# Kernel optimization log

Measured on AMD Instinct MI355X. Metric: run time of the kernel, lower is better.

The kernel has to match this reference:

```python
"""Hybrid autoregressive decoder block with Hymba-style parallel head groups.

One layer: RMSNorm -> single combined input projection whose columns are split
between a GLA head group (gated linear attention with low-rank data-dependent
decay, chunked form, causal) and a short gated convolution group
(y = B * conv3(C * h), causal depthwise width-3), the two group outputs are
concatenated and mapped by one output projection, residual add, RMSNorm ->
squared-ReLU MLP, residual add. 16 learned meta tokens are prepended before the
first layer and dropped after the final RMSNorm.

Inputs:  x (BATCH, SEQ, D_MODEL) float32, meta_tokens (N_META, D_MODEL), per-layer
         parameters with a leading DEPTH axis, final norm gain (D_MODEL,).
Output:  (BATCH, SEQ, D_MODEL)
"""
import jax
import jax.numpy as jnp
from jax import lax

D_MODEL = 1024
BATCH = 8
SEQ = 2048
DEPTH = 1

N_META = 16
GLA_WIDTH = D_MODEL // 2
GLA_HEADS = 4
GLA_DV = GLA_WIDTH // GLA_HEADS
GLA_DK = GLA_DV // 2
GLA_QK = GLA_HEADS * GLA_DK
GATE_RANK = 16
GATE_NORM = 16.0
CHUNK = 64
SUB = 16
CONV_CH = D_MODEL - GLA_WIDTH
CONV_K = 3
D_FF = 4 * D_MODEL
EPS = 1e-6
PROJ_SIZES = (GLA_QK, GLA_QK, GLA_WIDTH, GLA_WIDTH, GATE_RANK, CONV_CH, CONV_CH, CONV_CH)
PROJ_WIDTH = 2 * GLA_QK + 2 * GLA_WIDTH + GATE_RANK + 3 * CONV_CH


def rms_norm(x, w):
    xf = x.astype(jnp.float32)
    y = xf * lax.rsqrt(jnp.mean(xf * xf, axis=-1, keepdims=True) + EPS)
    return (y * w.astype(jnp.float32)).astype(x.dtype)


def split_cols(p):
    outs = []
    start = 0
    for s in PROJ_SIZES:
        outs.append(p[..., start:start + s])
        start += s
    return outs


def gla_chunked(q, k, v, gk):
    """Causal gated linear attention, chunked form.
    q, k, gk: (B, Lp, H, dk); v: (B, Lp, H, dv); Lp multiple of CHUNK; float32.
    gk is the per-step log decay (<= 0). S_t = diag(exp(gk_t)) S_{t-1} + k_t^T v_t,
    o_t = q_t S_t. Returns (B, Lp, H, dv)."""
    Bsz, Lp, H, dk = q.shape
    dv = v.shape[-1]
    N = Lp // CHUNK
    S = CHUNK // SUB

    def blk(t):
        return t.reshape(Bsz, N, S, SUB, H, t.shape[-1]).transpose(0, 4, 1, 2, 3, 5)

    q, k, v, gk = blk(q), blk(k), blk(v), blk(gk)
    b = jnp.cumsum(gk.reshape(Bsz, H, N, CHUNK, dk), axis=3).reshape(Bsz, H, N, S, SUB, dk)

    b_end = b[..., -1, :]
    r = jnp.concatenate([jnp.zeros_like(b_end[:, :, :, :1]), b_end[:, :, :, :-1]], axis=3)
    q_r = q * jnp.exp(b - r[..., None, :])
    lower = jnp.arange(S)[:, None] > jnp.arange(S)[None, :]
    expo = r[:, :, :, :, None, None, :] - b[:, :, :, None, :, :, :]
    expo = jnp.where(lower[:, :, None, None], expo, -jnp.inf)
    k_rel = k[:, :, :, None] * jnp.exp(expo)
    a_off = jnp.einsum('bhnsid,bhnstjd->bhnsitj', q_r, k_rel)

    causal = jnp.tril(jnp.ones((SUB, SUB), dtype=bool))
    pair = b[..., :, None, :] - b[..., None, :, :]
    pair = jnp.where(causal[:, :, None], pair, -jnp.inf)
    a_diag = jnp.einsum('bhnsid,bhnsjd,bhnsijd->bhnsij', q, k, jnp.exp(pair))
    eye = jnp.eye(S, dtype=a_off.dtype)
    a = a_off + a_diag[..., None, :] * eye[:, None, :, None]
    a = a.reshape(Bsz, H, N, CHUNK, CHUNK)

    qc = q.reshape(Bsz, H, N, CHUNK, dk)
    kc = k.reshape(Bsz, H, N, CHUNK, dk)
    vc = v.reshape(Bsz, H, N, CHUNK, dv)
    bc = b.reshape(Bsz, H, N, CHUNK, dk)
    o_intra = jnp.einsum('bhnij,bhnjv->bhniv', a, vc)

    b_last = bc[..., -1, :]
    kv = jnp.einsum('bhncd,bhncv->bhndv', kc * jnp.exp(b_last[..., None, :] - bc), vc)

    def step(h, inp):
        decay, kv_n = inp
        return h * decay[..., None] + kv_n, h

    h0 = jnp.zeros((Bsz, H, dk, dv), dtype=q.dtype)
    _, h_prev = lax.scan(step, h0, (jnp.moveaxis(jnp.exp(b_last), 2, 0), jnp.moveaxis(kv, 2, 0)))
    h_prev = jnp.moveaxis(h_prev, 0, 2)
    o_inter = jnp.einsum('bhncd,bhndv->bhncv', qc * jnp.exp(bc), h_prev)

    o = o_intra + o_inter
    return o.transpose(0, 2, 3, 1, 4).reshape(Bsz, Lp, H, dv)


def gla_branch(q, k, v, g, gr, w_gate_up, b_gate, norm_w):
    """GLA head group. q,k: (B,L,GLA_QK); v,g: (B,L,GLA_WIDTH); gr: (B,L,GATE_RANK)."""
    Bsz, L, _ = q.shape
    f32 = jnp.float32
    qh = q.astype(f32).reshape(Bsz, L, GLA_HEADS, GLA_DK) * (GLA_DK ** -0.5)
    kh = k.astype(f32).reshape(Bsz, L, GLA_HEADS, GLA_DK)
    vh = v.astype(f32).reshape(Bsz, L, GLA_HEADS, GLA_DV)
    gk = jax.nn.log_sigmoid(gr.astype(f32) @ w_gate_up.astype(f32) + b_gate.astype(f32)) / GATE_NORM
    gk = gk.reshape(Bsz, L, GLA_HEADS, GLA_DK)
    front = (-N_META) % CHUNK
    back = (-(front + L)) % CHUNK

    def padf(t):
        return jnp.pad(t, ((0, 0), (front, back), (0, 0), (0, 0)))

    o = gla_chunked(padf(qh), padf(kh), padf(vh), padf(gk))[:, front:front + L]
    o = rms_norm(o, norm_w)
    o = o.reshape(Bsz, L, GLA_WIDTH) * jax.nn.silu(g.astype(f32))
    return o.astype(q.dtype)


def short_conv_branch(cb, cc, cx, conv_w):
    """y = B * conv_w3(C * h), causal depthwise convolution over positions. (B,L,CONV_CH)."""
    u = cc * cx
    y = lax.conv_general_dilated(
        u, conv_w[:, None, :].astype(u.dtype), window_strides=(1,),
        padding=[(CONV_K - 1, 0)], dimension_numbers=('NWC', 'WIO', 'NWC'),
        feature_group_count=CONV_CH)
    return cb * y


def setup_inputs(seed: int = 0) -> dict:
    key = jax.random.key(seed)
    ks = jax.random.split(key, 14)
    n = jax.random.normal
    return {
        'x': n(ks[0], (BATCH, SEQ, D_MODEL), jnp.float32),
        'meta_tokens': n(ks[1], (N_META, D_MODEL), jnp.float32),
        'norm_mix_w': 1.0 + 0.01 * n(ks[2], (DEPTH, D_MODEL), jnp.float32),
        'w_in': n(ks[3], (DEPTH, D_MODEL, PROJ_WIDTH), jnp.float32) * D_MODEL ** -0.5,
        'w_gate_up': n(ks[4], (DEPTH, GATE_RANK, GLA_QK), jnp.float32) * GATE_RANK ** -0.5,
        'b_gate': 0.1 * n(ks[5], (DEPTH, GLA_QK), jnp.float32),
        'gla_norm_w': 1.0 + 0.01 * n(ks[6], (DEPTH, GLA_DV), jnp.float32),
        'conv_w': n(ks[7], (DEPTH, CONV_K, CONV_CH), jnp.float32) * CONV_K ** -0.5,
        'w_out': n(ks[8], (DEPTH, D_MODEL, D_MODEL), jnp.float32) * D_MODEL ** -0.5,
        'norm_mlp_w': 1.0 + 0.01 * n(ks[9], (DEPTH, D_MODEL), jnp.float32),
        'w_up': n(ks[10], (DEPTH, D_MODEL, D_FF), jnp.float32) * D_MODEL ** -0.5,
        'w_down': n(ks[11], (DEPTH, D_FF, D_MODEL), jnp.float32) * D_FF ** -0.5,
        'norm_final_w': 1.0 + 0.01 * n(ks[12], (D_MODEL,), jnp.float32),
    }


def reference(x, meta_tokens, norm_mix_w, w_in, w_gate_up, b_gate, gla_norm_w, conv_w,
              w_out, norm_mlp_w, w_up, w_down, norm_final_w):
    Bsz = x.shape[0]
    meta = jnp.broadcast_to(meta_tokens.astype(x.dtype)[None], (Bsz, N_META, D_MODEL))
    h = jnp.concatenate([meta, x], axis=1)
    for layer in range(DEPTH):
        hn = rms_norm(h, norm_mix_w[layer])
        proj = hn @ w_in[layer]
        q, k, v, g, gr, cb, cc, cx = split_cols(proj)
        y_gla = gla_branch(q, k, v, g, gr, w_gate_up[layer], b_gate[layer], gla_norm_w[layer])
        y_conv = short_conv_branch(cb, cc, cx, conv_w[layer]).astype(h.dtype)
        mixed = jnp.concatenate([y_gla.astype(h.dtype), y_conv], axis=-1) @ w_out[layer]
        h = h + mixed
        hn = rms_norm(h, norm_mlp_w[layer])
        h = h + jnp.square(jax.nn.relu(hn @ w_up[layer])) @ w_down[layer]
    out = rms_norm(h, norm_final_w)
    return out[:, N_META:]
```

## Files before the change

### kernel.hip

```cpp
#include <hip/hip_runtime.h>
#include <hip/hip_cooperative_groups.h>
#include <cstdio>
#include <cstdint>
#include <cmath>
namespace cg = cooperative_groups;
namespace pg8 {
#define PG8_LAS __attribute__((address_space(3)))
typedef unsigned short bf16_t;
typedef short bf16x8 __attribute__((ext_vector_type(8)));
typedef float f32x4 __attribute__((ext_vector_type(4)));
typedef unsigned u32x4 __attribute__((ext_vector_type(4)));
constexpr int BM = 256, BK = 64, HALF = 128, HTB = HALF * BK * 2  , STAGE_BYTES = 8 * HTB, NXCD = 8, WGM = 8;

__host__ __device__ __forceinline__ int lds_byte(int r, int c) { const int st = (r >> 4) * 2 + (c >> 5), rr = r & 15, cc = c & 31, ob = rr * 64 + cc * 2; return st * 1024 + (ob ^ (((ob >> 9) & 1) << 5)); }
__host__ __device__ __forceinline__ void stage_rc(int b, int& R, int& C) { const int st = b / 1024, sb = b % 1024, swz = sb ^ (((sb >> 9) & 1) << 5); R = (st >> 1) * 16 + swz / 64; C = (st & 1) * 32 + (swz % 64) / 2; }
__host__ __device__ __forceinline__ int perm32(int rho) { const int n = rho >> 4, i = rho & 15; return 8 * (i >> 2) + 4 * n + (i & 3); }

struct Unit { int pm, pn; };
struct Gemm { const bf16_t* A; const bf16_t* Bt; int M, N, K; };

struct StaticOrder {
    int nM, nN, nwg, G, c;
    __host__ __device__ void init(int M, int N, int G_, int c_) { nM = M / BM; nN = N / BM; nwg = nM * nN; G = G_; c = c_; }
    __host__ __device__ bool next(int i, Unit& u) const {
// ... 112 lines not shown
            PG8_LDB(B0, 1, 0); PG8_LDB(B1, 1, 1); PG8_SCHED; PG8_LDA(At, 1, 0); PG8_STAGE(PG8_SA(0, 1), a2 + hstep, voffA);
            PG8_WAIT_V(8); PG8_WAIT_L(0); PG8_BAR; PG8_MMA(0, 0, At, B0); PG8_MMA(0, 1, At, B1); PG8_BAR; PG8_SCHED;
            PG8_LDA(At, 1, 1); PG8_STAGE(PG8_SB(1, 0), b3, voffB); PG8_STAGE(PG8_SB(1, 1), b3 + hstep, voffB); PG8_STAGE(PG8_SA(1, 0), a3, voffA);
            PG8_WAIT_V(8); PG8_WAIT_L(0); PG8_BAR; PG8_MMA(1, 0, At, B0); PG8_MMA(1, 1, At, B1); PG8_BAR; PG8_SCHED;
            } else {
            PG8_LDB(B0, 0, 0); PG8_SCHED; PG8_LDA(At, 0, 0); PG8_STAGE(PG8_SA(1, 1), a1 + hstep, voffA);
            PG8_WAIT_L(8); PG8_BAR; PG8_WAIT_L(0); PG8_MMA(0, 0, At, B0); PG8_BAR; PG8_SCHED;
            PG8_LDB(B1, 0, 1); PG8_STAGE(PG8_SB(0, 0), b2, voffB);
            PG8_BAR; PG8_WAIT_L(0); PG8_MMA(0, 1, At, B1); PG8_BAR;
            PG8_LDA(At, 0, 1); PG8_STAGE(PG8_SA(0, 0), a2, voffA);
            PG8_BAR; PG8_WAIT_L(0); PG8_MMA(1, 0, At, B0); PG8_BAR; PG8_SCHED;
            PG8_STAGE(PG8_SB(0, 1), b2 + hstep, voffB);
            PG8_WAIT_V(6); PG8_BAR; PG8_MMA(1, 1, At, B1); PG8_BAR;
            PG8_LDB(B0, 1, 0); PG8_SCHED; PG8_LDA(At, 1, 0); PG8_STAGE(PG8_SA(0, 1), a2 + hstep, voffA);
            PG8_WAIT_L(8); PG8_BAR; PG8_WAIT_L(0); PG8_MMA(0, 0, At, B0); PG8_BAR; PG8_SCHED;
            PG8_LDB(B1, 1, 1); PG8_STAGE(PG8_SB(1, 0), b3, voffB);
            PG8_BAR; PG8_WAIT_L(0); PG8_MMA(0, 1, At, B1); PG8_BAR;
            PG8_LDA(At, 1, 1); PG8_STAGE(PG8_SA(1, 0), a3, voffA);
            PG8_BAR; PG8_WAIT_L(0); PG8_MMA(1, 0, At, B0); PG8_BAR; PG8_SCHED;
            PG8_STAGE(PG8_SB(1, 1), b3 + hstep, voffB);
            PG8_WAIT_V(6); PG8_BAR; PG8_MMA(1, 1, At, B1); PG8_BAR;
            }
        }
        if constexpr (ALIGN_EPI) { if (wr == 0) PG8_BAR; }
        if constexpr (!Epi::AFTER_DRAIN) { E(acc, cur, wr, wc, fr, fq); S.done(cur); }
        if (!has_next) break;
#pragma unroll
        for (int a = 0; a < 2; ++a)
#pragma unroll
            for (int b = 0; b < 2; ++b)
#pragma unroll
                for (int m = 0; m < 4; ++m)
#pragma unroll
                    for (int n = 0; n < 2; ++n) acc[a][b][m][n] = (f32x4){0.f, 0.f, 0.f, 0.f};
        cur = nxt; cA = nA; cB = nB; ++ui;
        if constexpr (ALIGN_EPI) { if (wr == 1) PG8_BAR; }
    }
    PG8_WAIT_V(0);
    if constexpr (!ALIGN_EPI) { if (wr == 0) PG8_BAR; }
    PG8_BAR;
    if constexpr (Epi::AFTER_DRAIN) { E.fused(acc, cur, wr, wc, fr, fq, lds, wid, lane); S.done(cur); }
#undef PG8_SA
#undef PG8_SB
#undef PG8_STAGE
#undef PG8_LDA
#undef PG8_LDB
#undef PG8_MMA
#undef PG8_WAIT_V
#undef PG8_WAIT_L
#undef PG8_BAR
#undef PG8_SCHED
}
}

#ifndef PG8_SP2
#define PG8_SP2 true
#endif
#ifndef PG8_ALIGN
#define PG8_ALIGN true
#endif
#ifndef SKIPMASK
#define SKIPMASK 0
#endif
#ifndef REPMASK
#define REPMASK 0
#endif
#ifndef EXTRA_SYNCS
#define EXTRA_SYNCS 0
#endif
#ifndef ONE_LAUNCH
#define ONE_LAUNCH 1
#endif
constexpr int NB = 8, SEQ = 2048, D = 1024, FF = 4096, M = NB * SEQ;
constexpr int NMETA = 16, MR = M + NMETA;
constexpr int PW = 3088, NP = 3072;
constexpr int C_Q = 0, C_K = 256, C_V = 512, C_G = 1024, C_CB = 1536, C_CC = 2048, C_CX = 2560;
constexpr int SRC_GR = 1536;
constexpr float EPS = 1e-6f;
constexpr size_t MiB = 1u << 20;
constexpr size_t WS_SS1 = 0, WS_SS2 = 256 * 1024;
constexpr size_t WS_WIN = 1 * MiB, WS_WOUT = 7 * MiB, WS_WUP = 9 * MiB, WS_WDN = 17 * MiB;
constexpr size_t WS_GR = 25 * MiB;
constexpr size_t WS_AGG = 27 * MiB, WS_DG = 35 * MiB;
constexpr size_t WS_XN = 36 * MiB;
constexpr size_t WS_PROJ = 68 * MiB;
constexpr size_t WS_MIX = 166 * MiB;
constexpr size_t WS_HB = 68 * MiB;
constexpr size_t WS_BAR = 512 * 1024, BAR_BYTES = 16384;
constexpr int LDS_BYTES = 147456, MISC_OFF = LDS_BYTES - 64;
constexpr int NWAVES = 8, NTHR = 512;

#define LAS __attribute__((address_space(3)))
typedef unsigned short bf16;
typedef unsigned v4u __attribute__((ext_vector_type(4)));
typedef unsigned v2u __attribute__((ext_vector_type(2)));
typedef float f32x4 __attribute__((ext_vector_type(4)));
#define LDS_WAIT() asm volatile("s_waitcnt lgkmcnt(0)" ::: "memory")
__device__ __forceinline__ unsigned f2bf(float f) { unsigned u = __builtin_bit_cast(unsigned, f); return (u + 0x7fffu + ((u >> 16) & 1u)) >> 16; }
__device__ __forceinline__ unsigned pk2(float lo, float hi) { return f2bf(lo) | (f2bf(hi) << 16); }
__device__ __forceinline__ float bflo(unsigned u) { return __builtin_bit_cast(float, u << 16); }
__device__ __forceinline__ float bfhi(unsigned u) { return __builtin_bit_cast(float, u & 0xffff0000u); }
__device__ __forceinline__ void unpack8(v4u p, float (&o)[8]) { o[0] = bflo(p.x); o[1] = bfhi(p.x); o[2] = bflo(p.y); o[3] = bfhi(p.y); o[4] = bflo(p.z); o[5] = bfhi(p.z); o[6] = bflo(p.w); o[7] = bfhi(p.w); }
__device__ __forceinline__ float wave_sum(float v) {
#pragma unroll
    for (int o = 1; o < 64; o <<= 1) v += __shfl_xor(v, o);
    return v;
}

template <bool WB> struct EpiRes {
    static constexpr bool PERM = false, AFTER_DRAIN = true;
    const float* base; float* out; pg8::bf16_t* hb; float* ss;
    __device__ __forceinline__ void fused(pg8::f32x4 (&acc)[2][2][4][2], const pg8::Unit& u, int wr, int wc, int fr, int fq, LAS unsigned char* lds, int wid, int lane) const {
        LAS float* P = (LAS float*)lds;
        const int col0 = u.pn * 256 + wc * 32 + 4 * fq;
#pragma unroll
        for (int ai = 0; ai < 2; ++ai)
#pragma unroll
            for (int m = 0; m < 4; ++m) {
                const int r = ai * 128 + wr * 64 + m * 16 + fr; const size_t off = (size_t)(u.pm * 256 + r) * D + col0; float s = 0.f;
#pragma unroll
                for (int bj = 0; bj < 2; ++bj)
#pragma unroll
                    for (int n = 0; n < 2; ++n) {
                        const f32x4 bs = *(const f32x4*)(base + off + bj * 128 + n * 16); const f32x4 v = acc[ai][bj][m][n] + bs;
                        *(f32x4*)(out + off + bj * 128 + n * 16) = v; s += (v[0] * v[0] + v[1] * v[1]) + (v[2] * v[2] + v[3] * v[3]);
                        if (WB) { v2u w; w.x = pk2(v[0], v[1]); w.y = pk2(v[2], v[3]); *(v2u*)(hb + off + bj * 128 + n * 16) = w; }
                    }
                s += __shfl_xor(s, 16); s += __shfl_xor(s, 32);
                if (fq == 0) P[r * 4 + wc] = s;
                if (m & 1) asm volatile("" ::: "memory");
            }
        __syncthreads();
        const int tid = wid * 64 + lane;
        if (tid < 256) { const f32x4 p = *(const LAS f32x4*)(P + tid * 4); ss[(size_t)(u.pm * 256 + tid) * 4 + u.pn] = (p[0] + p[1]) + (p[2] + p[3]); }
    }
};
struct EpiUp {
    static constexpr bool PERM = true, AFTER_DRAIN = false;
    pg8::bf16_t* O; int ldc; const float* ss;
    __device__ __forceinline__ void operator()(const pg8::f32x4 (&acc)[2][2][4][2], const pg8::Unit& u, int wr, int wc, int fr, int fq) const {
        const int row0 = u.pm * 256 + wr * 64 + fr, col0 = u.pn * 256 + wc * 32 + 8 * fq;
#pragma unroll
        for (int ai = 0; ai < 2; ++ai)
#pragma unroll
            for (int m = 0; m < 4; ++m) {
                const int row = row0 + ai * 128 + m * 16; const f32x4 s4 = *(const f32x4*)(ss + (size_t)row * 4);
                const float rstd = __builtin_amdgcn_rsqf(((s4[0] + s4[1]) + (s4[2] + s4[3])) * (1.0f / D) + EPS);
                pg8::bf16_t* rowp = O + (size_t)row * ldc + col0;
#pragma unroll
                for (int bj = 0; bj < 2; ++bj) {
                    f32x4 v0 = acc[ai][bj][m][0] * rstd, v1 = acc[ai][bj][m][1] * rstd;
#pragma unroll
                    for (int e = 0; e < 4; ++e) { const float a = fmaxf(v0[e], 0.f), b = fmaxf(v1[e], 0.f); v0[e] = a * a; v1[e] = b * b; }
                    v4u w; w.x = pg8::cvt_pk_bf16(v0[0], v0[1]); w.y = pg8::cvt_pk_bf16(v0[2], v0[3]); w.z = pg8::cvt_pk_bf16(v1[0], v1[1]); w.w = pg8::cvt_pk_bf16(v1[2], v1[3]);
                    *(v4u*)(rowp + bj * 128) = w;
                }
            }
    }
};

#define RLX_AGENT __ATOMIC_RELAXED, __HIP_MEMORY_SCOPE_AGENT
#define XB_TMO      128
#define XB_XCNT(j)  (256  + 64 * (j))
#define XB_XSUB(j)  (1280 + 64 * (j))
#define XB_XGEN(j)  (2304 + 64 * (j))
#define XB_TOP      3328
#define XB_TOPGEN   3392
#define XCD_BAR_WORDS 3456
#define XB_SPIN_CAP (1u << 18)

__device__ __forceinline__ unsigned xb_ld(unsigned* p)              { return __hip_atomic_load(p, __ATOMIC_RELAXED, __HIP_MEMORY_SCOPE_AGENT); }
__device__ __forceinline__ unsigned xb_add(unsigned* p, unsigned v) { return __hip_atomic_fetch_add(p, v, __ATOMIC_RELAXED, __HIP_MEMORY_SCOPE_AGENT); }
__device__ __forceinline__ unsigned xb_xcc_id() { return (unsigned)__builtin_amdgcn_s_getreg((3 << 11) | 20) & 0xFu; }
#define XB_SPIN(cond, bar) do { unsigned _sp = 0; while (cond) { __builtin_amdgcn_s_sleep(1); \
    if ((++_sp & 255u) == 0u) { if (xb_ld(&(bar)[XB_TMO])) break; if (_sp > XB_SPIN_CAP) { atomicAdd(&(bar)[XB_TMO], 1u); break; } } } } while (0)

struct XcdBarrier {
    unsigned* bar; unsigned x;
    volatile LAS unsigned* st;
};

__device__ __forceinline__ XcdBarrier xcd_barrier_post(unsigned* bar, volatile LAS unsigned* st) {
    XcdBarrier b; b.bar = bar; b.x = xb_xcc_id(); b.st = st;
    if (threadIdx.x == 0) (void)xb_add(&bar[XB_XCNT(b.x)], 1u);
    return b;
}
__device__ __forceinline__ void xcd_barrier_complete(unsigned* bar, unsigned x, unsigned& nloc, unsigned& nx) {
    const unsigned G = gridDim.x * gridDim.y * gridDim.z;
    unsigned sum, cnt, mine, sp = 0u;
    for (;;) {
        sum = 0u; cnt = 0u; mine = 0u;
#pragma unroll
        for (unsigned j = 0; j < 16; ++j) { const unsigned c = xb_ld(&bar[XB_XCNT(j)]); sum += c; cnt += (c > 0u) ? 1u : 0u; mine = (j == x) ? c : mine; }
        if (sum == G) break;
        __builtin_amdgcn_s_sleep(1);
        if ((++sp & 255u) == 0u) { if (xb_ld(&bar[XB_TMO])) break; if (sp > XB_SPIN_CAP) { atomicAdd(&bar[XB_TMO], 1u); break; } }
    }
    nloc = mine > 0u ? mine : 1u; nx = cnt > 0u ? cnt : 1u;
}

__device__ __forceinline__ void xcd_barrier(const XcdBarrier& b) {
    asm volatile("s_waitcnt vmcnt(0)" ::: "memory");
    __syncthreads();
    if (threadIdx.x == 0) {
        unsigned* bar = b.bar;
        __builtin_amdgcn_s_waitcnt(0);
        unsigned nloc = b.st[0], nx = b.st[1];
        if (nloc == 0u) { xcd_barrier_complete(bar, b.x, nloc, nx); b.st[0] = nloc; b.st[1] = nx; }
        const unsigned old = xb_add(&bar[XB_XSUB(b.x)], 1u);
        const unsigned gen = old / nloc;
        if (old + 1u == (gen + 1u) * nloc) {
            __builtin_amdgcn_fence(__ATOMIC_RELEASE, "agent");
            asm volatile("s_waitcnt vmcnt(0)" ::: "memory");
            const unsigned og = xb_add(&bar[XB_TOP], 1u);
            const unsigned tg = og / nx;
            if (og + 1u == (tg + 1u) * nx) xb_add(&bar[XB_TOPGEN], 1u);
            else XB_SPIN(xb_ld(&bar[XB_TOPGEN]) == tg, bar);
            __builtin_amdgcn_fence(__ATOMIC_ACQUIRE, "agent");
            xb_add(&bar[XB_XGEN(b.x)], 1u);
            asm volatile("s_waitcnt vmcnt(0)" ::: "memory");
        } else {
            XB_SPIN(xb_ld(&bar[XB_XGEN(b.x)]) == gen, bar);
            __builtin_amdgcn_fence(__ATOMIC_ACQUIRE, "agent");
            asm volatile("s_waitcnt vmcnt(0)" ::: "memory");
        }
    }
    __syncthreads();
}

struct Args { const float* in[13]; float* out; unsigned char* ws; int ph_lo, ph_hi; };
struct Frame {
    LAS unsigned char* lds; int tid, lane, wave, G, bx;
    const float *x, *meta, *nmix, *win, *wgu, *bgate, *gnw, *convw, *wout, *nmlp, *wup, *wdn, *nfin; float* out;
    bf16 *WinT, *WoutT, *WupT, *WdnT, *XN, *PROJ, *MIX, *HB; float *GR, *AGG, *DG, *SS1, *SS2;
};

__device__ __forceinline__ void p0_transpose_item(const float* W, int ldw, int K, bf16* WT, int n0, int sc0, int k0, const float* kscale, float cscale, LAS float* scr, int lane) {
#pragma unroll 8
    for (int i = 0; i < 32; ++i) { const int kk = 2 * i + (lane >> 5); float s = cscale; if (kscale) s *= kscale[k0 + kk]; scr[kk * 33 + (lane & 31)] = W[(size_t)(k0 + kk) * ldw + sc0 + (lane & 31)] * s; }
    LDS_WAIT(); asm volatile("" ::: "memory");
    const int c = lane & 7;
#pragma unroll
    for (int j = 0; j < 4; ++j) { const int n = (lane >> 3) + 8 * j; const LAS float* s = scr + (8 * c) * 33 + n;
        v4u o; o.x = pk2(s[0 * 33], s[1 * 33]); o.y = pk2(s[2 * 33], s[3 * 33]); o.z = pk2(s[4 * 33], s[5 * 33]); o.w = pk2(s[6 * 33], s[7 * 33]);
        *(v4u*)(WT + (size_t)(n0 + n) * K + k0 + 8 * c) = o; }
    LDS_WAIT(); asm volatile("" ::: "memory");
}
__device__ __forceinline__ void p0_prologue(Frame& F) {
    const int tid = F.tid, lane = F.lane, wave = F.wave;
    if (F.bx < 28) {
        LAS float* xm = (LAS float*)F.lds;
        LAS float* red = xm + 16384;
#pragma unroll
        for (int rr = 0; rr < 2; ++rr) {
            const int r = 2 * wave + rr; const f32x4* xr = (const f32x4*)(F.meta + (size_t)r * D) + lane; const f32x4* nw = (const f32x4*)F.nmix + lane;
            f32x4 v[4]; float s = 0.f;
#pragma unroll
            for (int j = 0; j < 4; ++j) { v[j] = xr[64 * j]; s += (v[j][0] * v[j][0] + v[j][1] * v[j][1]) + (v[j][2] * v[j][2] + v[j][3] * v[j][3]); }
            const float rstd = 1.0f / sqrtf(wave_sum(s) * (1.0f / D) + EPS);
#pragma unroll
            for (int j = 0; j < 4; ++j) { const f32x4 w4 = nw[64 * j];
#pragma unroll
                for (int i = 0; i < 4; ++i) xm[(256 * j + 4 * lane + i) * 16 + r] = v[j][i] * rstd * w4[i]; }
        }
        __syncthreads();
        {
            const int j = F.bx * 64 + lane; const int pc = j < 768 ? 256 + j : 2048 + (j - 768); const int sc = pc < 1536 ? pc : pc + 16;
            float acc[16];
#pragma unroll
            for (int r = 0; r < 16; ++r) acc[r] = 0.f;
            const float* wp = F.win + (size_t)(128 * wave) * PW + sc;
#pragma unroll 4
            for (int k = 0; k < 128; ++k) {
                const float wv = wp[(size_t)k * PW]; const LAS f32x4* xp = (const LAS f32x4*)(xm + (128 * wave + k) * 16);
#pragma unroll
                for (int q = 0; q < 4; ++q) { const f32x4 x4 = xp[q];
#pragma unroll
                    for (int i = 0; i < 4; ++i) acc[4 * q + i] += x4[i] * wv; }
            }
#pragma unroll
            for (int r = 0; r < 16; ++r) red[(wave * 16 + r) * 64 + lane] = acc[r];
        }
        __syncthreads();
#pragma unroll
        for (int i = 0; i < 2; ++i) {
            const int o = tid + 512 * i, r = o >> 6, l = o & 63; float s = 0.f;
#pragma unroll
            for (int w = 0; w < 8; ++w) s += red[(w * 16 + r) * 64 + l];
            const int j = F.bx * 64 + l; const int pc = j < 768 ? 256 + j : 2048 + (j - 768);
            F.PROJ[(size_t)(M + r) * NP + pc] = (bf16)f2bf(s);
        }
        __syncthreads();
    }
    {
        LAS float* scr = (LAS float*)(F.lds + wave * 16384);
        const int gw = F.bx * NWAVES + wave, NGW = F.G * NWAVES;
        constexpr int I_IN = 16 * 96, I_OUT = 16 * 32, I_UP = 16 * 128, I_DN = 64 * 32, NITEMS = I_IN + I_OUT + I_UP + I_DN;
        for (int it = gw; it < NITEMS; it += NGW) {
            int r = it;
            if (r < I_IN) { const int kb = r / 96, nb = r % 96, n0 = 32 * nb; p0_transpose_item(F.win, PW, D, F.WinT, n0, n0 < 1536 ? n0 : n0 + 16, 64 * kb, nullptr, n0 < 256 ? 0.125f : 1.0f, scr, lane); continue; } r -= I_IN;
            if (r < I_OUT) { const int kb = r / 32, nb = r % 32; p0_transpose_item(F.wout, D, D, F.WoutT, 32 * nb, 32 * nb, 64 * kb, nullptr, 1.0f, scr, lane); continue; } r -= I_OUT;
            if (r < I_UP) { const int kb = r / 128, nb = r % 128; p0_transpose_item(F.wup, FF, D, F.WupT, 32 * nb, 32 * nb, 64 * kb, F.nmlp, 1.0f, scr, lane); continue; } r -= I_UP;
            { const int kb = r / 32, nb = r % 32; p0_transpose_item(F.wdn, D, FF, F.WdnT, 32 * nb, 32 * nb, 64 * kb, nullptr, 1.0f, scr, lane); }
        }
    }
    __syncthreads();
    {
        LAS f32x4* T = (LAS f32x4*)F.lds;
#pragma unroll
        for (int i = 0; i < 8; ++i) { const int e = tid + 512 * i, ln = e & 63, c4 = (e >> 6) & 3, kg = e >> 8; const int k = 256 * (kg >> 2) + 4 * ln + (kg & 3);
            T[e] = *(const f32x4*)(F.win + (size_t)k * PW + SRC_GR + 4 * c4); }
        __syncthreads();
        const int gw = F.bx * NWAVES + wave, NGW = F.G * NWAVES;
        const f32x4* nw = (const f32x4*)F.nmix + lane;
        f32x4 nw4[4];
#pragma unroll
        for (int j = 0; j < 4; ++j) nw4[j] = nw[64 * j];
        for (int m = gw; m < MR; m += NGW) {
            asm volatile("" ::: "memory");
            const f32x4* xr = (const f32x4*)(m < M ? F.x + (size_t)m * D : F.meta + (size_t)(m - M) * D) + lane;
            f32x4 v[4]; float s = 0.f;
#pragma unroll
            for (int j = 0; j < 4; ++j) { v[j] = xr[64 * j]; s += (v[j][0] * v[j][0] + v[j][1] * v[j][1]) + (v[j][2] * v[j][2] + v[j][3] * v[j][3]); }
            const float rstd = 1.0f / sqrtf(wave_sum(s) * (1.0f / D) + EPS);
#pragma unroll
            for (int j = 0; j < 4; ++j) v[j] = v[j] * rstd * nw4[j];
            if (m < M) { unsigned long long* o8 = (unsigned long long*)(F.XN + (size_t)m * D) + lane;
#pragma unroll
                for (int j = 0; j < 4; ++j) o8[64 * j] = (unsigned long long)pk2(v[j][0], v[j][1]) | ((unsigned long long)pk2(v[j][2], v[j][3]) << 32); }
            float acc[16];
#pragma unroll
            for (int c = 0; c < 16; ++c) acc[c] = 0.f;
#pragma unroll
            for (int kg = 0; kg < 16; ++kg) { const float xv = v[kg >> 2][kg & 3];
#pragma unroll
                for (int c4 = 0; c4 < 4; ++c4) { const f32x4 w4 = T[(kg * 4 + c4) * 64 + lane];
#pragma unroll
                    for (int i = 0; i < 4; ++i) acc[4 * c4 + i] += xv * w4[i]; } }
            float r8[8], r4[4], r2[2], r1;
#pragma unroll
            for (int i = 0; i < 8; ++i) { const bool up = lane & 32; const float send = up ? acc[i] : acc[i + 8], keep = up ? acc[i + 8] : acc[i]; r8[i] = keep + __shfl_xor(send, 32); }
#pragma unroll
            for (int i = 0; i < 4; ++i) { const bool up = lane & 16; const float send = up ? r8[i] : r8[i + 4], keep = up ? r8[i + 4] : r8[i]; r4[i] = keep + __shfl_xor(send, 16); }
#pragma unroll
            for (int i = 0; i < 2; ++i) { const bool up = lane & 8; const float send = up ? r4[i] : r4[i + 2], keep = up ? r4[i + 2] : r4[i]; r2[i] = keep + __shfl_xor(send, 8); }
            { const bool up = lane & 4; const float send = up ? r2[0] : r2[1], keep = up ? r2[1] : r2[0]; r1 = keep + __shfl_xor(send, 4); }
            r1 += __shfl_xor(r1, 2); r1 += __shfl_xor(r1, 1);
            if ((lane & 3) == 0) F.GR[(size_t)m * 16 + (lane >> 2)] = r1;
        }
    }
    __syncthreads();
}

typedef short bf16x8 __attribute__((ext_vector_type(8)));
constexpr int GRS = 144;
constexpr int G_TOT = 0, G_EBL = 2048, G_RED = 2304, G_GR = 4352, G_QB = 8448, G_KB = 17664, G_KDT = 26880, G_AM = 36096, G_VT = 45312, G_HT = 63744, G_END = 82176;
static_assert(G_END <= MISC_OFF, "GLA LDS map");
__device__ __forceinline__ LAS unsigned char* opqb(LAS unsigned char* p) { asm volatile("" : "+v"(p)); return p; }
struct GlaRaw { unsigned q[8], k[8], v[16]; f32x4 gr; };
__device__ __forceinline__ float bfbits(unsigned u) { return __builtin_bit_cast(float, u << 16); }

template <bool FULL>
__device__ __forceinline__ void gla_load_raw(GlaRaw& R, const bf16* PROJ, const float* GR, int hh, bool meta, size_t m0, int tid) {
    const int d = tid & 63, tb = tid >> 6;
#pragma unroll
    for (int i = 0; i < 8; ++i) { const int t = 8 * tb + i; const bool ok = !meta || t >= 48; const size_t row = meta ? (size_t)(M + (ok ? t - 48 : 0)) : m0 + t;
        const bf16* p = PROJ + row * NP + hh * 64 + d; R.k[i] = ok ? (unsigned)p[C_K] : 0u; if (FULL) R.q[i] = ok ? (unsigned)p[C_Q] : 0u; else R.q[i] = 0u; }
    const int dvi = tid & 127, tq = tid >> 7;
#pragma unroll
    for (int i = 0; i < 16; ++i) { const int t = 16 * tq + i; const bool ok = !meta || t >= 48; const size_t row = meta ? (size_t)(M + (ok ? t - 48 : 0)) : m0 + t;
        R.v[i] = ok ? (unsigned)PROJ[row * NP + C_V + hh * 128 + dvi] : 0u; }
    R.gr = (f32x4){0.f, 0.f, 0.f, 0.f};
    if (tid < 256) { const int t = tid >> 2; const bool ok = !meta || t >= 48; const size_t row = meta ? (size_t)(M + (ok ? t - 48 : 0)) : m0 + t; R.gr = *(const f32x4*)(GR + row * 16 + 4 * (tid & 3)); }
}
template <bool FULL>
__device__ __forceinline__ void gla_stage_a(LAS unsigned char* lds, const GlaRaw& R, const float (&wgr)[16], float bg, bool meta, int tid, float& dprod) {
    const int d = tid & 63, tb = tid >> 6;
    if (tid < 256) *(LAS f32x4*)(lds + G_GR + tid * 16) = R.gr;
    { const int dvi = tid & 127, tq = tid >> 7; v4u lo, hi;
      lo.x = R.v[0] | (R.v[1] << 16); lo.y = R.v[2] | (R.v[3] << 16); lo.z = R.v[4] | (R.v[5] << 16); lo.w = R.v[6] | (R.v[7] << 16);
      hi.x = R.v[8] | (R.v[9] << 16); hi.y = R.v[10] | (R.v[11] << 16); hi.z = R.v[12] | (R.v[13] << 16); hi.w = R.v[14] | (R.v[15] << 16);
      *(LAS v4u*)(lds + G_VT + dvi * GRS + tq * 32) = lo; *(LAS v4u*)(lds + G_VT + dvi * GRS + tq * 32 + 16) = hi; }
    __syncthreads();
    float p[8];
#pragma unroll
    for (int i = 0; i < 8; ++i) { const int t = 8 * tb + i; const LAS f32x4* gp = (const LAS f32x4*)(lds + G_GR + t * 64); float z = bg;
#pragma unroll
        for (int q4 = 0; q4 < 4; ++q4) { const f32x4 g4 = gp[q4]; z += g4[0] * wgr[4 * q4] + g4[1] * wgr[4 * q4 + 1] + g4[2] * wgr[4 * q4 + 2] + g4[3] * wgr[4 * q4 + 3]; }
        const float ls = fminf(z, 0.f) - __logf(1.0f + __expf(-fabsf(z)));
        const float gk = (!meta || t >= 48) ? ls * (1.0f / 16.0f) : 0.f; p[i] = i ? p[i - 1] + gk : gk; }
    *(LAS float*)(lds + G_TOT + (tb * 64 + d) * 4) = p[7];
    __syncthreads();
    float off = 0.f, bl = 0.f;
#pragma unroll
    for (int j = 0; j < 8; ++j) { const float tv = *(const LAS float*)(lds + G_TOT + (j * 64 + d) * 4); bl += tv; off += (j < tb) ? tv : 0.f; }
    float kd[8];
#pragma unroll
    for (int i = 0; i < 8; ++i) { const int t = 8 * tb + i; const float bi = off + p[i], kf = bfbits(R.k[i]); kd[i] = kf * __expf(bl - bi);
        if (FULL) { const float qf = bfbits(R.q[i]);
            *(LAS unsigned short*)(lds + G_QB + t * GRS + 2 * d) = (unsigned short)f2bf(qf * __expf(bi));
            *(LAS unsigned short*)(lds + G_KB + t * GRS + 2 * d) = (unsigned short)f2bf(kf * __expf(-bi)); } }
    { v4u w; w.x = pk2(kd[0], kd[1]); w.y = pk2(kd[2], kd[3]); w.z = pk2(kd[4], kd[5]); w.w = pk2(kd[6], kd[7]); *(LAS v4u*)(lds + G_KDT + d * GRS + tb * 16) = w; }
    if (tb == 0) { const float e = __expf(bl); *(LAS float*)(lds + G_EBL + d * 4) = e; dprod *= e; }
    __syncthreads();
}
__device__ __forceinline__ void gla_state_mma(LAS unsigned char* lds, const bf16x8 (&va)[2], pg8::f32x4 (&hacc)[4], int r16, int kq) {
#pragma unroll
    for (int nb = 0; nb < 4; ++nb) { const float e = *(const LAS float*)(lds + G_EBL + (16 * nb + r16) * 4); hacc[nb] = hacc[nb] * e;
#pragma unroll
        for (int kk = 0; kk < 2; ++kk) { const bf16x8 bfr = *(const LAS bf16x8*)(lds + G_KDT + (16 * nb + r16) * GRS + kk * 64 + kq * 16);
            hacc[nb] = __builtin_amdgcn_mfma_f32_16x16x32_bf16(va[kk], bfr, hacc[nb], 0, 0, 0); } }
}
__device__ __forceinline__ void gla_load_va(LAS unsigned char* lds, bf16x8 (&va)[2], int w, int r16, int kq) {
#pragma unroll
    for (int kk = 0; kk < 2; ++kk) va[kk] = *(const LAS bf16x8*)(lds + G_VT + (16 * w + r16) * GRS + kk * 64 + kq * 16);
}
__device__ __forceinline__ void gla_write_ht(LAS unsigned char* hTw, const pg8::f32x4 (&hacc)[4], int r16, int kq) {
#pragma unroll
    for (int nb = 0; nb < 4; ++nb)
#pragma unroll
        for (int ii = 0; ii < 4; ++ii) *(LAS unsigned short*)(hTw + (4 * kq + ii) * GRS + (16 * nb + r16) * 2) = (unsigned short)f2bf(hacc[nb][ii]);
}
__device__ __forceinline__ void gla_state_chunk(LAS unsigned char* lds, const Frame& F, int hh, bool meta, size_t m0, const float (&wgr)[16], float bg, pg8::f32x4 (&hacc)[4], float& dprod) {
    const int tid = F.tid, w = tid >> 6, r16 = tid & 15, kq = (tid >> 4) & 3;
    GlaRaw R; gla_load_raw<false>(R, F.PROJ, F.GR, hh, meta, m0, tid);
    gla_stage_a<false>(lds, R, wgr, bg, meta, tid, dprod);
    bf16x8 va[2]; gla_load_va(lds, va, w, r16, kq);
    gla_state_mma(lds, va, hacc, r16, kq);
    __syncthreads();
}
__device__ __forceinline__ void gla_load_gate(const Frame& F, int hh, float (&wgr)[16], float& bg) {
    const int d = F.tid & 63;
#pragma unroll
    for (int r = 0; r < 16; ++r) wgr[r] = F.wgu[r * 256 + hh * 64 + d];
    bg = F.bgate[hh * 64 + d];
}
// ... 47 lines not shown
        gla_write_ht(hTw, hacc, r16, kq);
        for (int cc = 0; cc < 4; ++cc) {
            asm volatile("" ::: "memory");
            const size_t m0 = (size_t)b * SEQ + (size_t)(4 * g + cc) * 64;
            { GlaRaw R; gla_load_raw<true>(R, F.PROJ, F.GR, hh, false, m0, tid); gla_stage_a<true>(lds, R, wgr, bg, false, tid, dprod); }
            {
                const int jb = w & 3, ib0 = (w >> 2) * 2; bf16x8 a[2];
#pragma unroll
                for (int kk = 0; kk < 2; ++kk) a[kk] = *(const LAS bf16x8*)(lds + G_KB + (16 * jb + r16) * GRS + kk * 64 + kq * 16);
#pragma unroll
                for (int e = 0; e < 2; ++e) { const int ib = ib0 + e; pg8::f32x4 acc = (pg8::f32x4){0.f, 0.f, 0.f, 0.f};
#pragma unroll
                    for (int kk = 0; kk < 2; ++kk) { const bf16x8 bfr = *(const LAS bf16x8*)(lds + G_QB + (16 * ib + r16) * GRS + kk * 64 + kq * 16); acc = __builtin_amdgcn_mfma_f32_16x16x32_bf16(a[kk], bfr, acc, 0, 0, 0); }
                    const int i = 16 * ib + r16, j0 = 16 * jb + 4 * kq; v2u wv;
                    wv.x = pk2(j0 <= i ? acc[0] : 0.f, j0 + 1 <= i ? acc[1] : 0.f); wv.y = pk2(j0 + 2 <= i ? acc[2] : 0.f, j0 + 3 <= i ? acc[3] : 0.f);
                    *(LAS v2u*)(lds + G_AM + i * GRS + j0 * 2) = wv; }
            }
            v2u gq[4];
#pragma unroll
            for (int nb = 0; nb < 4; ++nb) gq[nb] = *(const v2u*)(F.PROJ + (m0 + 16 * nb + r16) * NP + C_G + hh * 128 + 16 * w + 4 * kq);
            __syncthreads();
            pg8::f32x4 o[4];
            {
                bf16x8 va[2], ha[2]; gla_load_va(lds, va, w, r16, kq);
#pragma unroll
                for (int kk = 0; kk < 2; ++kk) ha[kk] = *(const LAS bf16x8*)(hTw + r16 * GRS + kk * 64 + kq * 16);
#pragma unroll
                for (int nb = 0; nb < 4; ++nb) { pg8::f32x4 acc = (pg8::f32x4){0.f, 0.f, 0.f, 0.f};
#pragma unroll
                    for (int kk = 0; kk < 2; ++kk) { const bf16x8 bfr = *(const LAS bf16x8*)(lds + G_AM + (16 * nb + r16) * GRS + kk * 64 + kq * 16); acc = __builtin_amdgcn_mfma_f32_16x16x32_bf16(va[kk], bfr, acc, 0, 0, 0); }
#pragma unroll
                    for (int kk = 0; kk < 2; ++kk) { const bf16x8 bfr = *(const LAS bf16x8*)(lds + G_QB + (16 * nb + r16) * GRS + kk * 64 + kq * 16); acc = __builtin_amdgcn_mfma_f32_16x16x32_bf16(ha[kk], bfr, acc, 0, 0, 0); }
                    o[nb] = acc; }
                gla_state_mma(lds, va, hacc, r16, kq);
                gla_write_ht(hTw, hacc, r16, kq);
            }
#pragma unroll
            for (int nb = 0; nb < 4; ++nb) { float s = (o[nb][0] * o[nb][0] + o[nb][1] * o[nb][1]) + (o[nb][2] * o[nb][2] + o[nb][3] * o[nb][3]); s += __shfl_xor(s, 16); s += __shfl_xor(s, 32);
                if (kq == 0) *(LAS float*)(lds + G_RED + (w * 64 + 16 * nb + r16) * 4) = s; }
            __syncthreads();
#pragma unroll
            for (int nb = 0; nb < 4; ++nb) { float s = 0.f;
#pragma unroll
                for (int ww = 0; ww < 8; ++ww) s += *(const LAS float*)(lds + G_RED + (ww * 64 + 16 * nb + r16) * 4);
                const float rstd = 1.0f / sqrtf(s * (1.0f / 128.0f) + EPS);
                const float g0 = bflo(gq[nb].x), g1 = bfhi(gq[nb].x), g2 = bflo(gq[nb].y), g3 = bfhi(gq[nb].y);
                const float y0 = o[nb][0] * rstd * nw4[0] * (g0 / (1.0f + __expf(-g0))), y1 = o[nb][1] * rstd * nw4[1] * (g1 / (1.0f + __expf(-g1)));
                const float y2 = o[nb][2] * rstd * nw4[2] * (g2 / (1.0f + __expf(-g2))), y3 = o[nb][3] * rstd * nw4[3] * (g3 / (1.0f + __expf(-g3)));
                v2u wv; wv.x = pk2(y0, y1); wv.y = pk2(y2, y3);
                *(v2u*)(F.MIX + (m0 + 16 * nb + r16) * D + hh * 128 + 16 * w + 4 * kq) = wv; }
        }
        {
            const int cgp = tid & 63, rs = tid >> 6, ch = 8 * cgp; const size_t ms = (size_t)64 * u + rs * 8;
            float w0[8], w1[8], w2[8];
#pragma unroll
            for (int q = 0; q < 2; ++q) { const f32x4 a = *(const f32x4*)(F.convw + ch + 4 * q), bb = *(const f32x4*)(F.convw + 512 + ch + 4 * q), cc4 = *(const f32x4*)(F.convw + 1024 + ch + 4 * q);
#pragma unroll
                for (int e = 0; e < 4; ++e) { w0[4 * q + e] = a[e]; w1[4 * q + e] = bb[e]; w2[4 * q + e] = cc4[e]; } }
            const bool first = (ms % SEQ) == 0;
            float u2[8], u1[8], u0[8];
            conv_loadu(F.PROJ, first ? (size_t)(M + 14) : ms - 2, ch, u2);
            conv_loadu(F.PROJ, first ? (size_t)(M + 15) : ms - 1, ch, u1);
#pragma unroll 2
            for (int r = 0; r < 8; ++r) { const size_t row = ms + r; conv_loadu(F.PROJ, row, ch, u0);
                const v4u cb8 = *(const v4u*)(F.PROJ + row * NP + C_CB + ch); float cb[8], y[8]; unpack8(cb8, cb);
#pragma unroll
                for (int e = 0; e < 8; ++e) { y[e] = cb[e] * (w0[e] * u2[e] + w1[e] * u1[e] + w2[e] * u0[e]); u2[e] = u1[e]; u1[e] = u0[e]; }
                v4u wv; wv.x = pk2(y[0], y[1]); wv.y = pk2(y[2], y[3]); wv.z = pk2(y[4], y[5]); wv.w = pk2(y[6], y[7]);
                *(v4u*)(F.MIX + row * D + 512 + ch) = wv; }
        }
        __syncthreads();
    }
}

__global__ void __launch_bounds__(NTHR, 2) fwd(Args args) {
    extern __shared__ __attribute__((aligned(16))) unsigned char lds[];
    cg::grid_group grid = cg::this_grid();
    Frame F;
    F.lds = (LAS unsigned char*)lds; F.tid = threadIdx.x; F.lane = F.tid & 63; F.wave = __builtin_amdgcn_readfirstlane(F.tid >> 6); F.G = gridDim.x; F.bx = blockIdx.x;
    F.x = args.in[0]; F.meta = args.in[1]; F.nmix = args.in[2]; F.win = args.in[3]; F.wgu = args.in[4]; F.bgate = args.in[5]; F.gnw = args.in[6]; F.convw = args.in[7];
    F.wout = args.in[8]; F.nmlp = args.in[9]; F.wup = args.in[10]; F.wdn = args.in[11]; F.nfin = args.in[12]; F.out = args.out;
    unsigned char* ws = args.ws;
    F.WinT = (bf16*)(ws + WS_WIN); F.WoutT = (bf16*)(ws + WS_WOUT); F.WupT = (bf16*)(ws + WS_WUP); F.WdnT = (bf16*)(ws + WS_WDN);
    F.XN = (bf16*)(ws + WS_XN); F.PROJ = (bf16*)(ws + WS_PROJ); F.MIX = (bf16*)(ws + WS_MIX); F.HB = (bf16*)(ws + WS_HB);
    F.GR = (float*)(ws + WS_GR); F.AGG = (float*)(ws + WS_AGG); F.DG = (float*)(ws + WS_DG); F.SS1 = (float*)(ws + WS_SS1); F.SS2 = (float*)(ws + WS_SS2);
    const int lo = args.ph_lo, hi = args.ph_hi;
    if (F.tid < 16) ((volatile LAS unsigned*)(F.lds + MISC_OFF))[F.tid] = 0u;
    __syncthreads();
    XcdBarrier bar = xcd_barrier_post((unsigned*)(ws + WS_BAR), (volatile LAS unsigned*)(F.lds + MISC_OFF));
    if (hi == 99) grid.sync();
#define IN(k) (lo <= (k) && (k) < hi)
#define SEAM(k) do { if (IN(k) && IN((k) + 1)) xcd_barrier(bar); } while (0)
    if (IN(0) && !(SKIPMASK & 1)) { p0_prologue(F); if (REPMASK & 1) { xcd_barrier(bar); p0_prologue(F); } } SEAM(0);
    if (IN(1) && !(SKIPMASK & 2)) {
        pg8::Gemm g{F.XN, F.WinT, M, NP, D}; pg8::StaticOrder S; S.init(M, NP, F.G, F.bx);
        pg8::EpiBf16<0> E{F.PROJ, NP, nullptr, 0, 0, 1.0f};
        pg8::gemm_phase<pg8::EpiBf16<0>, pg8::StaticOrder, PG8_ALIGN, PG8_SP2>(F.lds, g, S, E);
    } SEAM(1);
    if (IN(2) && !(SKIPMASK & 4)) { p2a_phase(F); if (REPMASK & 4) { xcd_barrier(bar); p2a_phase(F); } } SEAM(2);
    if (IN(3) && !(SKIPMASK & 8)) { p2b_phase(F); if (REPMASK & 8) { xcd_barrier(bar); p2b_phase(F); } } SEAM(3);
    for (int es = 0; es < EXTRA_SYNCS; ++es) xcd_barrier(bar);
    if (IN(4) && !(SKIPMASK & 16)) {
        pg8::Gemm g{F.MIX, F.WoutT, M, D, D}; pg8::StaticOrder S; S.init(M, D, F.G, F.bx);
        EpiRes<true> E{F.x, F.out, F.XN, F.SS1};
        pg8::gemm_phase<EpiRes<true>, pg8::StaticOrder, false, PG8_SP2>(F.lds, g, S, E);
    } SEAM(4);
    if (IN(5) && !(SKIPMASK & 32)) {
        pg8::Gemm g{F.XN, F.WupT, M, FF, D}; pg8::StaticOrder S; S.init(M, FF, F.G, F.bx);
        EpiUp E{F.HB, FF, F.SS1};
        pg8::gemm_phase<EpiUp, pg8::StaticOrder, PG8_ALIGN, PG8_SP2>(F.lds, g, S, E);
    } SEAM(5);
    if (IN(6) && !(SKIPMASK & 64)) {
        pg8::Gemm g{F.HB, F.WdnT, M, D, FF}; pg8::StaticOrder S; S.init(M, D, F.G, F.bx);
        EpiRes<false> E{F.out, F.out, nullptr, F.SS2};
        pg8::gemm_phase<EpiRes<false>, pg8::StaticOrder, false, PG8_SP2>(F.lds, g, S, E);
    } SEAM(6);
    if (IN(7) && !(SKIPMASK & 128)) {
        const int gw = F.bx * NWAVES + F.wave, NGW = F.G * NWAVES; const f32x4* nw = (const f32x4*)F.nfin + F.lane;
        f32x4 nw4[4];
#pragma unroll
        for (int j = 0; j < 4; ++j) nw4[j] = nw[64 * j];
        for (int m = gw; m < M; m += NGW) {
            f32x4* xr = (f32x4*)(F.out + (size_t)m * D) + F.lane; const f32x4 s4 = *(const f32x4*)(F.SS2 + (size_t)m * 4);
            const float rstd = 1.0f / sqrtf(((s4[0] + s4[1]) + (s4[2] + s4[3])) * (1.0f / D) + EPS);
#pragma unroll
            for (int j = 0; j < 4; ++j) { const f32x4 v = xr[64 * j]; xr[64 * j] = v * rstd * nw4[j]; }
        }
    }
#undef IN
#undef SEAM
}

extern "C" void kernel_launch(void* const* d_in, const int* in_sizes, int n_in, void* d_out, int out_size, void* d_ws, size_t ws_size, hipStream_t stream) {
    static int grid = 0;
    if (grid == 0) {
        if (n_in != 13 || out_size != M * D || ws_size < 200 * MiB) { fprintf(stderr, "kernel_launch: unexpected problem shape\n"); grid = -1; return; }
        if (hipFuncSetAttribute((const void*)fwd, hipFuncAttributeMaxDynamicSharedMemorySize, LDS_BYTES) != hipSuccess) { fprintf(stderr, "kernel_launch: hipFuncSetAttribute failed\n"); grid = -1; return; }
        grid = 256;
    }
    if (grid < 0) return;
    Args a{};
    for (int i = 0; i < 13; ++i) a.in[i] = (const float*)d_in[i];
    a.out = (float*)d_out; a.ws = (unsigned char*)d_ws;
    if (hipMemsetAsync((char*)d_ws + WS_BAR, 0, BAR_BYTES, stream) != hipSuccess) { fprintf(stderr, "kernel_launch: memset of the barrier words failed\n"); return; }
#if ONE_LAUNCH
    a.ph_lo = 0; a.ph_hi = 8;
    void* kargs[] = {&a};
    hipError_t e = hipLaunchCooperativeKernel((void*)fwd, dim3(grid), dim3(NTHR), kargs, LDS_BYTES, stream);
    if (e != hipSuccess) fprintf(stderr, "cooperative launch failed: %s (grid %d)\n", hipGetErrorString(e), grid);
#else
    for (int p = 0; p < 8; ++p) { a.ph_lo = p; a.ph_hi = p + 1; hipLaunchKernelGGL(fwd, dim3(grid), dim3(NTHR), LDS_BYTES, stream, a); }
#endif
}
```

Measured before the change: 626.7 us.

## Keep residual in bf16 between GEMMs and move meta-token projection to MFMA

The out-projection epilogue no longer writes the fp32 residual to the output buffer. It writes only a bf16 copy, and the down-projection epilogue reads that bf16 residual back instead of re-reading fp32 output. This cuts global traffic in both residual epilogues at the cost of rounding the residual stream to bf16. The scalar fp32 meta-token projection in the prologue is replaced by a small MFMA kernel at the start of the input-projection phase, which uses bf16 normalized meta rows stored in a new workspace slot.

```diff
diff --git a/kernel.hip b/kernel.hip
--- a/kernel.hip
+++ b/kernel.hip
@@ -218,6 +218,7 @@
 constexpr size_t WS_WIN = 1 * MiB, WS_WOUT = 7 * MiB, WS_WUP = 9 * MiB, WS_WDN = 17 * MiB;
 constexpr size_t WS_GR = 25 * MiB;
 constexpr size_t WS_AGG = 27 * MiB, WS_DG = 35 * MiB;
+constexpr size_t WS_XNM = 35 * MiB + 65536;
 constexpr size_t WS_XN = 36 * MiB;
 constexpr size_t WS_PROJ = 68 * MiB;
 constexpr size_t WS_MIX = 166 * MiB;
@@ -258,8 +259,10 @@
                 for (int bj = 0; bj < 2; ++bj)
 #pragma unroll
                     for (int n = 0; n < 2; ++n) {
-                        const f32x4 bs = *(const f32x4*)(base + off + bj * 128 + n * 16); const f32x4 v = acc[ai][bj][m][n] + bs;
-                        *(f32x4*)(out + off + bj * 128 + n * 16) = v; s += (v[0] * v[0] + v[1] * v[1]) + (v[2] * v[2] + v[3] * v[3]);
+                        f32x4 bs; if (WB) bs = *(const f32x4*)(base + off + bj * 128 + n * 16); else { const v2u hb2 = *(const v2u*)(hb + off + bj * 128 + n * 16); bs = (f32x4){bflo(hb2.x), bfhi(hb2.x), bflo(hb2.y), bfhi(hb2.y)}; }
+                        const f32x4 v = acc[ai][bj][m][n] + bs;
+                        if (!WB) *(f32x4*)(out + off + bj * 128 + n * 16) = v;
+                        s += (v[0] * v[0] + v[1] * v[1]) + (v[2] * v[2] + v[3] * v[3]);
                         if (WB) { v2u w; w.x = pk2(v[0], v[1]); w.y = pk2(v[2], v[3]); *(v2u*)(hb + off + bj * 128 + n * 16) = w; }
                     }
                 s += __shfl_xor(s, 16); s += __shfl_xor(s, 32);
@@ -368,7 +371,7 @@
 struct Frame {
     LAS unsigned char* lds; int tid, lane, wave, G, bx;
     const float *x, *meta, *nmix, *win, *wgu, *bgate, *gnw, *convw, *wout, *nmlp, *wup, *wdn, *nfin; float* out;
-    bf16 *WinT, *WoutT, *WupT, *WdnT, *XN, *PROJ, *MIX, *HB; float *GR, *AGG, *DG, *SS1, *SS2;
+    bf16 *WinT, *WoutT, *WupT, *WdnT, *XN, *XNM, *PROJ, *MIX, *HB; float *GR, *AGG, *DG, *SS1, *SS2;
 };
 
 __device__ __forceinline__ void p0_transpose_item(const float* W, int ldw, int K, bf16* WT, int n0, int sc0, int k0, const float* kscale, float cscale, LAS float* scr, int lane) {
@@ -384,50 +387,6 @@
 }
 __device__ __forceinline__ void p0_prologue(Frame& F) {
     const int tid = F.tid, lane = F.lane, wave = F.wave;
-    if (F.bx < 28) {
-        LAS float* xm = (LAS float*)F.lds;
-        LAS float* red = xm + 16384;
-#pragma unroll
-        for (int rr = 0; rr < 2; ++rr) {
-            const int r = 2 * wave + rr; const f32x4* xr = (const f32x4*)(F.meta + (size_t)r * D) + lane; const f32x4* nw = (const f32x4*)F.nmix + lane;
-            f32x4 v[4]; float s = 0.f;
-#pragma unroll
-            for (int j = 0; j < 4; ++j) { v[j] = xr[64 * j]; s += (v[j][0] * v[j][0] + v[j][1] * v[j][1]) + (v[j][2] * v[j][2] + v[j][3] * v[j][3]); }
-            const float rstd = 1.0f / sqrtf(wave_sum(s) * (1.0f / D) + EPS);
-#pragma unroll
-            for (int j = 0; j < 4; ++j) { const f32x4 w4 = nw[64 * j];
-#pragma unroll
-                for (int i = 0; i < 4; ++i) xm[(256 * j + 4 * lane + i) * 16 + r] = v[j][i] * rstd * w4[i]; }
-        }
-        __syncthreads();
-        {
-            const int j = F.bx * 64 + lane; const int pc = j < 768 ? 256 + j : 2048 + (j - 768); const int sc = pc < 1536 ? pc : pc + 16;
-            float acc[16];
-#pragma unroll
-            for (int r = 0; r < 16; ++r) acc[r] = 0.f;
-            const float* wp = F.win + (size_t)(128 * wave) * PW + sc;
-#pragma unroll 4
-            for (int k = 0; k < 128; ++k) {
-                const float wv = wp[(size_t)k * PW]; const LAS f32x4* xp = (const LAS f32x4*)(xm + (128 * wave + k) * 16);
-#pragma unroll
-                for (int q = 0; q < 4; ++q) { const f32x4 x4 = xp[q];
-#pragma unroll
-                    for (int i = 0; i < 4; ++i) acc[4 * q + i] += x4[i] * wv; }
-            }
-#pragma unroll
-            for (int r = 0; r < 16; ++r) red[(wave * 16 + r) * 64 + lane] = acc[r];
-        }
-        __syncthreads();
-#pragma unroll
-        for (int i = 0; i < 2; ++i) {
-            const int o = tid + 512 * i, r = o >> 6, l = o & 63; float s = 0.f;
-#pragma unroll
-            for (int w = 0; w < 8; ++w) s += red[(w * 16 + r) * 64 + l];
-            const int j = F.bx * 64 + l; const int pc = j < 768 ? 256 + j : 2048 + (j - 768);
-            F.PROJ[(size_t)(M + r) * NP + pc] = (bf16)f2bf(s);
-        }
-        __syncthreads();
-    }
     {
         LAS float* scr = (LAS float*)(F.lds + wave * 16384);
         const int gw = F.bx * NWAVES + wave, NGW = F.G * NWAVES;
@@ -461,7 +420,7 @@
             const float rstd = 1.0f / sqrtf(wave_sum(s) * (1.0f / D) + EPS);
 #pragma unroll
             for (int j = 0; j < 4; ++j) v[j] = v[j] * rstd * nw4[j];
-            if (m < M) { unsigned long long* o8 = (unsigned long long*)(F.XN + (size_t)m * D) + lane;
+            { unsigned long long* o8 = (unsigned long long*)(m < M ? F.XN + (size_t)m * D : F.XNM + (size_t)(m - M) * D) + lane;
 #pragma unroll
                 for (int j = 0; j < 4; ++j) o8[64 * j] = (unsigned long long)pk2(v[j][0], v[j][1]) | ((unsigned long long)pk2(v[j][2], v[j][3]) << 32); }
             float acc[16];
@@ -488,6 +447,30 @@
     __syncthreads();
 }
 
+
+typedef short bf16x8m __attribute__((ext_vector_type(8)));
+__device__ __forceinline__ void p1_meta_proj(Frame& F) {
+    if (F.bx < 56) {
+        const int w = F.wave, lane = F.lane, r16 = lane & 15, kq = lane >> 4, cb = 2 * F.bx + (w >> 2), ks = w & 3;
+        const int j = 16 * cb + r16, pc = j < 768 ? 256 + j : 2048 + (j - 768);
+        const bf16* ap = F.XNM + (size_t)r16 * D + ks * 256 + 8 * kq; const bf16* bp = F.WinT + (size_t)pc * D + ks * 256 + 8 * kq;
+        bf16x8m af[8], bfr[8];
+#pragma unroll
+        for (int kk = 0; kk < 8; ++kk) { af[kk] = *(const bf16x8m*)(ap + 32 * kk); bfr[kk] = *(const bf16x8m*)(bp + 32 * kk); }
+        pg8::f32x4 acc = (pg8::f32x4){0.f, 0.f, 0.f, 0.f};
+#pragma unroll
+        for (int kk = 0; kk < 8; ++kk) acc = __builtin_amdgcn_mfma_f32_16x16x32_bf16(af[kk], bfr[kk], acc, 0, 0, 0);
+        LAS f32x4* red = (LAS f32x4*)F.lds;
+        red[w * 64 + lane] = acc;
+        __syncthreads();
+        if (ks == 0) { f32x4 s = red[w * 64 + lane];
+#pragma unroll
+            for (int q = 1; q < 4; ++q) { const f32x4 t = red[(w + q) * 64 + lane]; s = s + t; }
+#pragma unroll
+            for (int ii = 0; ii < 4; ++ii) F.PROJ[(size_t)(M + 4 * kq + ii) * NP + pc] = (bf16)f2bf(s[ii]); }
+        __syncthreads();
+    }
+}
 typedef short bf16x8 __attribute__((ext_vector_type(8)));
 constexpr int GRS = 144;
 constexpr int G_TOT = 0, G_EBL = 2048, G_RED = 2304, G_GR = 4352, G_QB = 8448, G_KB = 17664, G_KDT = 26880, G_AM = 36096, G_VT = 45312, G_HT = 63744, G_END = 82176;
@@ -701,7 +684,7 @@
     F.wout = args.in[8]; F.nmlp = args.in[9]; F.wup = args.in[10]; F.wdn = args.in[11]; F.nfin = args.in[12]; F.out = args.out;
     unsigned char* ws = args.ws;
     F.WinT = (bf16*)(ws + WS_WIN); F.WoutT = (bf16*)(ws + WS_WOUT); F.WupT = (bf16*)(ws + WS_WUP); F.WdnT = (bf16*)(ws + WS_WDN);
-    F.XN = (bf16*)(ws + WS_XN); F.PROJ = (bf16*)(ws + WS_PROJ); F.MIX = (bf16*)(ws + WS_MIX); F.HB = (bf16*)(ws + WS_HB);
+    F.XN = (bf16*)(ws + WS_XN); F.XNM = (bf16*)(ws + WS_XNM); F.PROJ = (bf16*)(ws + WS_PROJ); F.MIX = (bf16*)(ws + WS_MIX); F.HB = (bf16*)(ws + WS_HB);
     F.GR = (float*)(ws + WS_GR); F.AGG = (float*)(ws + WS_AGG); F.DG = (float*)(ws + WS_DG); F.SS1 = (float*)(ws + WS_SS1); F.SS2 = (float*)(ws + WS_SS2);
     const int lo = args.ph_lo, hi = args.ph_hi;
     if (F.tid < 16) ((volatile LAS unsigned*)(F.lds + MISC_OFF))[F.tid] = 0u;
@@ -712,6 +695,7 @@
 #define SEAM(k) do { if (IN(k) && IN((k) + 1)) xcd_barrier(bar); } while (0)
     if (IN(0) && !(SKIPMASK & 1)) { p0_prologue(F); if (REPMASK & 1) { xcd_barrier(bar); p0_prologue(F); } } SEAM(0);
     if (IN(1) && !(SKIPMASK & 2)) {
+        p1_meta_proj(F);
         pg8::Gemm g{F.XN, F.WinT, M, NP, D}; pg8::StaticOrder S; S.init(M, NP, F.G, F.bx);
         pg8::EpiBf16<0> E{F.PROJ, NP, nullptr, 0, 0, 1.0f};
         pg8::gemm_phase<pg8::EpiBf16<0>, pg8::StaticOrder, PG8_ALIGN, PG8_SP2>(F.lds, g, S, E);
@@ -731,7 +715,7 @@
     } SEAM(5);
     if (IN(6) && !(SKIPMASK & 64)) {
         pg8::Gemm g{F.HB, F.WdnT, M, D, FF}; pg8::StaticOrder S; S.init(M, D, F.G, F.bx);
-        EpiRes<false> E{F.out, F.out, nullptr, F.SS2};
+        EpiRes<false> E{nullptr, F.out, F.XN, F.SS2};
         pg8::gemm_phase<EpiRes<false>, pg8::StaticOrder, false, PG8_SP2>(F.lds, g, S, E);
     } SEAM(6);
     if (IN(7) && !(SKIPMASK & 128)) {
```

New measurement: 567.0 us. 9.5% less time.
